# Performance work log

Measured on AMD Instinct MI355X. Metric: run time of the kernel, lower is better.

## Reference

```python
import jax, jax.numpy as jnp
from jax import lax

D_MODEL = 1024
BATCH = 32
SEQ = 2048
DEPTH = 1
DEC_BATCH = 2
DEC_SEQ = 16384

N_Q_HEADS = 8
N_KV_HEADS = 2
HEAD_DIM = 64
ATTN_WIDTH = N_Q_HEADS * HEAD_DIM
KV_WIDTH = N_KV_HEADS * HEAD_DIM
WINDOW = 128
BLOCK = 128
ROPE_THETA = 10000.0
LRU_WIDTH = 512
LRU_BLOCKS = 8
LRU_BLOCK_DIM = LRU_WIDTH // LRU_BLOCKS
LRU_C = 8.0
CONV_WIDTH = 4
CONV_LEFT = 2
MIX_WIDTH = ATTN_WIDTH + LRU_WIDTH
IN_WIDTH = ATTN_WIDTH + 2 * KV_WIDTH + 2 * LRU_WIDTH
PEER_HEADS = 8
PEER_NKEYS = 128
PEER_EXPERTS = PEER_NKEYS * PEER_NKEYS
PEER_DKEY = 256
PEER_HALF = PEER_DKEY // 2
PEER_TOPK = 16
PEER_CHUNK = 128
PLE_DIM = 256
EPS = 1e-6


def rms_norm(x, g):
    xf = x.astype(jnp.float32)
    y = xf * lax.rsqrt(jnp.mean(xf * xf, axis=-1, keepdims=True) + EPS)
    return (y * g.astype(jnp.float32)).astype(x.dtype)


def apply_rope(t):
    seq = t.shape[1]
    half = HEAD_DIM // 2
    inv_freq = ROPE_THETA ** (-jnp.arange(half, dtype=jnp.float32) / half)
    ang = jnp.arange(seq, dtype=jnp.float32)[:, None] * inv_freq[None, :]
    cos = jnp.cos(ang)[None, :, None, :]
    sin = jnp.sin(ang)[None, :, None, :]
    tf = t.astype(jnp.float32)
    t1, t2 = tf[..., :half], tf[..., half:]
    return jnp.concatenate([t1 * cos - t2 * sin, t2 * cos + t1 * sin], axis=-1).astype(t.dtype)


def banded_window_attention(q, k, v, sink):
    b, s = q.shape[0], q.shape[1]
    nb = s // BLOCK
    grp = N_Q_HEADS // N_KV_HEADS
    qb = q.astype(jnp.float32).reshape(b, nb, BLOCK, N_KV_HEADS, grp, HEAD_DIM)

    def bands(t):
        tp = jnp.pad(t.astype(jnp.float32), ((0, 0), (BLOCK, BLOCK), (0, 0), (0, 0)))
        tp = tp.reshape(b, nb + 2, BLOCK, N_KV_HEADS, HEAD_DIM)
        return jnp.concatenate([tp[:, :-2], tp[:, 1:-1], tp[:, 2:]], axis=2)

    kb = bands(k)
    vb = bands(v)
    scores = jnp.einsum('bnqkgd,bnckd->bnkgqc', qb, kb) * (HEAD_DIM ** -0.5)
    qpos = jnp.arange(nb)[:, None] * BLOCK + jnp.arange(BLOCK)[None, :]
    kpos = (jnp.arange(nb)[:, None] - 1) * BLOCK + jnp.arange(3 * BLOCK)[None, :]
    valid = ((jnp.abs(qpos[:, :, None] - kpos[:, None, :]) <= WINDOW)
             & (kpos[:, None, :] >= 0) & (kpos[:, None, :] < s))
    scores = jnp.where(valid[None, :, None, None], scores, -jnp.inf)
    sink_l = sink.astype(jnp.float32).reshape(N_KV_HEADS, grp)[None, None, :, :, None, None]
    m = jnp.maximum(jnp.max(scores, axis=-1, keepdims=True), sink_l)
    e = jnp.exp(scores - m)
    denom = jnp.sum(e, axis=-1, keepdims=True) + jnp.exp(sink_l - m)
    out = jnp.einsum('bnkgqc,bnckd->bnqkgd', e / denom, vb)
    return out.reshape(b, s, ATTN_WIDTH)


def centred_dwconv(x, w, bias):
    y = lax.conv_general_dilated(
        x, w[:, None, :].astype(x.dtype), window_strides=(1,),
        padding=[(CONV_LEFT, CONV_WIDTH - 1 - CONV_LEFT)],
        dimension_numbers=('NWC', 'WIO', 'NWC'), feature_group_count=LRU_WIDTH)
    return y + bias.astype(x.dtype)


def linear_combine(left, right):
    a_l, h_l = left
    a_r, h_r = right
    return a_l * a_r, a_r * h_l + h_r


def rglru_scan(xc, wa, ba, wx, bx, lam):
    b, s, _ = xc.shape
    xf = xc.astype(jnp.float32)
    xb = xf.reshape(b, s, LRU_BLOCKS, LRU_BLOCK_DIM)
    gate_r = jax.nn.sigmoid(jnp.einsum('bshi,hij->bshj', xb, wa.astype(jnp.float32)).reshape(b, s, LRU_WIDTH)
                            + ba.astype(jnp.float32))
    gate_i = jax.nn.sigmoid(jnp.einsum('bshi,hij->bshj', xb, wx.astype(jnp.float32)).reshape(b, s, LRU_WIDTH)
                            + bx.astype(jnp.float32))
    log_a = LRU_C * gate_r * jax.nn.log_sigmoid(lam.astype(jnp.float32))
    a = jnp.exp(log_a)
    u = jnp.sqrt(-jnp.expm1(2.0 * log_a)) * (gate_i * xf)
    _, h = lax.associative_scan(linear_combine, (a, u), axis=1)
    return h


def peer_ffn(x, wq, keys, u_tab, v_tab):
    b, s, d = x.shape
    xt = x.reshape(-1, PEER_CHUNK, d)

    def retrieve(xc):
        q = (xc @ wq).astype(jnp.float32).reshape(PEER_CHUNK, PEER_HEADS, 2, PEER_HALF)
        sub = jnp.einsum('thpd,hpkd->thpk', q, keys.astype(jnp.float32))
        sub_s, sub_i = lax.top_k(sub, PEER_TOPK)
        cand_s = (sub_s[:, :, 0, :, None] + sub_s[:, :, 1, None, :]).reshape(PEER_CHUNK, PEER_HEADS, -1)
        cand_i = (sub_i[:, :, 0, :, None] * PEER_NKEYS + sub_i[:, :, 1, None, :]).reshape(PEER_CHUNK, PEER_HEADS, -1)
        best_s, pos = lax.top_k(cand_s, PEER_TOPK)
        idx = jnp.take_along_axis(cand_i, pos, axis=-1)
        g = jax.nn.softmax(best_s, axis=-1)
        u_e = jnp.take(u_tab, idx, axis=0).astype(jnp.float32)
        act = jax.nn.gelu(jnp.einsum('td,thkd->thk', xc.astype(jnp.float32), u_e))
        v_e = jnp.take(v_tab, idx, axis=0).astype(jnp.float32)
        return jnp.einsum('thk,thkd->td', g * act, v_e).astype(xc.dtype)

    return lax.map(retrieve, xt).reshape(b, s, d)


def setup_inputs(seed: int = 0) -> dict:
    key = jax.random.key(seed)
    ks = jax.random.split(key, 26)
    nrm = jax.random.normal
    f32 = jnp.float32
    uu = jax.random.uniform(ks[13], (DEPTH, 2, LRU_WIDTH), f32, minval=0.9, maxval=0.999)
    a0 = uu ** (1.0 / LRU_C)
    lru_lambda = jnp.log(a0) - jnp.log1p(-a0)
    return {
        'x_prompt': nrm(ks[0], (BATCH, SEQ, D_MODEL), f32),
        'x_sample': nrm(ks[1], (DEC_BATCH, DEC_SEQ, D_MODEL), f32),
        'p_prompt': nrm(ks[2], (DEPTH, BATCH, SEQ, PLE_DIM), f32),
        'p_sample': nrm(ks[3], (DEPTH, DEC_BATCH, DEC_SEQ, PLE_DIM), f32),
        'mix_norm_g': 1.0 + 0.05 * nrm(ks[4], (DEPTH, D_MODEL), f32),
        'w_in': nrm(ks[5], (DEPTH, D_MODEL, IN_WIDTH), f32) * D_MODEL ** -0.5,
        'attn_sink': 0.5 * nrm(ks[6], (DEPTH, N_Q_HEADS), f32),
        'conv_w': 0.5 * nrm(ks[7], (DEPTH, CONV_WIDTH, LRU_WIDTH), f32),
        'conv_b': 0.01 * nrm(ks[8], (DEPTH, LRU_WIDTH), f32),
        'lru_wa': nrm(ks[9], (DEPTH, 2, LRU_BLOCKS, LRU_BLOCK_DIM, LRU_BLOCK_DIM), f32) * LRU_BLOCK_DIM ** -0.5,
        'lru_ba': 0.01 * nrm(ks[10], (DEPTH, 2, LRU_WIDTH), f32),
        'lru_wx': nrm(ks[11], (DEPTH, 2, LRU_BLOCKS, LRU_BLOCK_DIM, LRU_BLOCK_DIM), f32) * LRU_BLOCK_DIM ** -0.5,
        'lru_bx': 0.01 * nrm(ks[12], (DEPTH, 2, LRU_WIDTH), f32),
        'lru_lambda': lru_lambda,
        'attn_out_norm_g': 1.0 + 0.05 * nrm(ks[14], (DEPTH, ATTN_WIDTH), f32),
        'lru_out_norm_g': 1.0 + 0.05 * nrm(ks[15], (DEPTH, LRU_WIDTH), f32),
        'w_out': nrm(ks[16], (DEPTH, MIX_WIDTH, D_MODEL), f32) * MIX_WIDTH ** -0.5,
        'ffn_norm_g': 1.0 + 0.05 * nrm(ks[17], (DEPTH, D_MODEL), f32),
        'peer_wq': nrm(ks[18], (DEPTH, D_MODEL, PEER_HEADS * PEER_DKEY), f32) * D_MODEL ** -0.5,
        'peer_keys': nrm(ks[19], (DEPTH, PEER_HEADS, 2, PEER_NKEYS, PEER_HALF), f32) * PEER_HALF ** -0.5,
        'peer_u': nrm(ks[20], (DEPTH, PEER_EXPERTS, D_MODEL), f32) * D_MODEL ** -0.5,
        'peer_v': 0.3 * nrm(ks[21], (DEPTH, PEER_EXPERTS, D_MODEL), f32),
        'ple_norm_g': 1.0 + 0.05 * nrm(ks[22], (DEPTH, D_MODEL), f32),
        'ple_w_gate': nrm(ks[23], (DEPTH, D_MODEL, D_MODEL), f32) * D_MODEL ** -0.5,
        'ple_w_proj': nrm(ks[24], (DEPTH, PLE_DIM, D_MODEL), f32) * PLE_DIM ** -0.5,
        'final_norm_g': 1.0 + 0.05 * nrm(ks[25], (D_MODEL,), f32),
    }


def reference(x_prompt, x_sample, p_prompt, p_sample, mix_norm_g, w_in, attn_sink, conv_w, conv_b,
              lru_wa, lru_ba, lru_wx, lru_bx, lru_lambda, attn_out_norm_g, lru_out_norm_g, w_out,
              ffn_norm_g, peer_wq, peer_keys, peer_u, peer_v, ple_norm_g, ple_w_gate, ple_w_proj,
              final_norm_g):
    o1 = ATTN_WIDTH
    o2 = o1 + KV_WIDTH
    o3 = o2 + KV_WIDTH
    o4 = o3 + LRU_WIDTH

    def encoder(x, p):
        h = x
        b, s, _ = x.shape
        for l in range(DEPTH):
            xn = rms_norm(h, mix_norm_g[l])
            z = xn @ w_in[l]
            q, k, v, xr, gr = jnp.split(z, [o1, o2, o3, o4], axis=-1)
            q = apply_rope(q.reshape(b, s, N_Q_HEADS, HEAD_DIM))
            k = apply_rope(k.reshape(b, s, N_KV_HEADS, HEAD_DIM))
            v = v.reshape(b, s, N_KV_HEADS, HEAD_DIM)
            attn = banded_window_attention(q, k, v, attn_sink[l]).astype(h.dtype)
            xc = centred_dwconv(xr, conv_w[l], conv_b[l])
            h_fwd = rglru_scan(xc, lru_wa[l, 0], lru_ba[l, 0], lru_wx[l, 0], lru_bx[l, 0], lru_lambda[l, 0])
            h_bwd = jnp.flip(rglru_scan(jnp.flip(xc, axis=1), lru_wa[l, 1], lru_ba[l, 1], lru_wx[l, 1],
                                        lru_bx[l, 1], lru_lambda[l, 1]), axis=1)
            lru = (jax.nn.gelu(gr.astype(jnp.float32)) * (h_fwd + h_bwd)).astype(h.dtype)
            merged = jnp.concatenate([rms_norm(attn, attn_out_norm_g[l]), rms_norm(lru, lru_out_norm_g[l])], axis=-1)
            h = h + merged @ w_out[l]
            h = h + peer_ffn(rms_norm(h, ffn_norm_g[l]), peer_wq[l], peer_keys[l], peer_u[l], peer_v[l])
            gate = jax.nn.sigmoid(rms_norm(h, ple_norm_g[l]) @ ple_w_gate[l])
            h = h + gate * (p[l] @ ple_w_proj[l])
        return rms_norm(h, final_norm_g)

    y_prompt = encoder(x_prompt, p_prompt)
    y_sample = encoder(x_sample, p_sample)
    return (y_prompt, y_sample)
```

## Files before the change

kernel.hip:

```cpp
#include <hip/hip_runtime.h>
#include <hip/hip_cooperative_groups.h>
#include <cstdio>
#include <cstdint>
namespace cg = cooperative_groups;

typedef unsigned short bf16_t;
typedef __bf16 bf16x8 __attribute__((ext_vector_type(8)));
typedef __bf16 bf16x2v __attribute__((ext_vector_type(2)));
typedef float f32x4 __attribute__((ext_vector_type(4)));
typedef float f32x16 __attribute__((ext_vector_type(16)));
typedef float f32x2 __attribute__((ext_vector_type(2)));

constexpr int NT = 98304;
constexpr int NTP = 65536;
constexpr float EPS = 1e-6f;
constexpr int LDS_BYTES = 147456;
constexpr int NTHREADS = 512;
#define REP_GEMM 1
#define REP_MIX 1
#define REP_PEER 1

constexpr size_t MiB = 1ull << 20;
constexpr size_t OFF_R0 = 0;
constexpr size_t OFF_R1 = 192 * MiB;
// ... 449 lines not shown
#pragma unroll
                for (int i = 0; i < 16; ++i) {
                    const float pv = fexp(S[kb][i] - mn);
                    S[kb][i] = pv;
                    ps += pv;
                }
            l = l * alpha + ps;
#pragma unroll
            for (int i = 0; i < 16; ++i) { O0[i] *= alpha; O1[i] *= alpha; }
#pragma unroll
            for (int kb = 0; kb < 4; ++kb)
#pragma unroll
                for (int s2 = 0; s2 < 2; ++s2) {
                    uint4 pw;
                    pw.x = pk2(S[kb][8 * s2 + 0], S[kb][8 * s2 + 1]); pw.y = pk2(S[kb][8 * s2 + 2], S[kb][8 * s2 + 3]);
                    pw.z = pk2(S[kb][8 * s2 + 4], S[kb][8 * s2 + 5]); pw.w = pk2(S[kb][8 * s2 + 6], S[kb][8 * s2 + 7]);
                    const bf16x8 pf = __builtin_bit_cast(bf16x8, pw);
                    const bf16_t* vp = Vt + tl * 388 + ch * 128 + kb * 32 + 16 * s2 + 4 * half;
                    uint4 vw;
                    uint2 a0 = *(const uint2*)vp, a1 = *(const uint2*)(vp + 8);
                    vw.x = a0.x; vw.y = a0.y; vw.z = a1.x; vw.w = a1.y;
                    O0 = __builtin_amdgcn_mfma_f32_32x32x16_bf16(__builtin_bit_cast(bf16x8, vw), pf, O0, 0, 0, 0);
                    const bf16_t* vp1 = vp + 32 * 388;
                    a0 = *(const uint2*)vp1; a1 = *(const uint2*)(vp1 + 8);
                    vw.x = a0.x; vw.y = a0.y; vw.z = a1.x; vw.w = a1.y;
                    O1 = __builtin_amdgcn_mfma_f32_32x32x16_bf16(__builtin_bit_cast(bf16x8, vw), pf, O1, 0, 0, 0);
                }
        }
        const float lt = l + xor32(l, lane);
        const float inv = frcp(lt);
        bf16_t* op = AT + (size_t)(g0 + qrow) * 512 + hq * 64 + 4 * half;
#pragma unroll
        for (int i4 = 0; i4 < 4; ++i4) {
            f32x4 a, b;
#pragma unroll
            for (int q = 0; q < 4; ++q) { a[q] = O0[4 * i4 + q] * inv; b[q] = O1[4 * i4 + q] * inv; }
            st4bf(op + 8 * i4, a);
            st4bf(op + 32 + 8 * i4, b);
        }
    }
}

#define WAVE_LDS_FENCE() asm volatile("s_waitcnt lgkmcnt(0)" ::: "memory")
template <bool FINAL>
__device__ __forceinline__ void lru_unit(const P& p, char* shm, int blk, const int wv) {
    char* ws = p.ws;
    int c, nc; tile_seq(blk, c, nc);
    const int g0 = blk * 128;
    const int seq_lo = g0 - c * 128, seq_hi = seq_lo + nc * 128;
    const int tid = opaque_tid(wv), w = wv, lane = tid & 63, half = lane >> 5, tl = lane & 31;
    float* abuf = (float*)shm + w * (2 * 32 * 68);
    float* ubuf = abuf + 32 * 68;
    bf16_t* xt = (bf16_t*)abuf;
    float* ssq = (float*)(shm + 139264);
    const bf16_t* XR = (const bf16_t*)(ws + OFF_XR);
    const bf16_t* GR = (const bf16_t*)(ws + OFF_GR);
    const bf16_t* LW = (const bf16_t*)(ws + OFF_LW);
    const float* LS = (const float*)(ws + OFF_LS);
    float* AGG = (float*)(ws + OFF_AGG);
    bf16_t* HF = (bf16_t*)(ws + OFF_HF);
    bf16_t* MRG = (bf16_t*)(ws + OFF_MRG);
    const int chn = w * 64 + lane;
    __syncthreads();
    if (FINAL) {
        if (tid < 32) ssq[tid] = 0.f;
        __syncthreads();
    }
    for (int dir = 0; dir < 2; ++dir) {
        float h = 0.f, Ap = 1.f;
        if (FINAL) {
            if (dir == 0) {
                for (int cc = 0; cc < c; ++cc) {
                    const int tile = blk - c + cc;
                    const float A_ = AGG[(size_t)(tile * 2 + 0) * 1024 + chn], H_ = AGG[(size_t)(tile * 2 + 0) * 1024 + 512 + chn];
                    h = A_ * h + H_;
                }
            } else {
                for (int cc = nc - 1; cc > c; --cc) {
                    const int tile = blk - c + cc;
                    const float A_ = AGG[(size_t)(tile * 2 + 1) * 1024 + chn], H_ = AGG[(size_t)(tile * 2 + 1) * 1024 + 512 + chn];
                    h = A_ * h + H_;
                }
            }
        }
        for (int ibi = 0; ibi < 4; ++ibi) {
            const int ib = dir ? 3 - ibi : ibi;
            const int t0 = g0 + ib * 32;
            WAVE_LDS_FENCE();
#pragma unroll
            for (int i = 0; i < 5; ++i) {
                const int rowi = (lane >> 3) + 8 * i;
                const int tt = t0 - 2 + rowi;
                uint4 v = make_uint4(0u, 0u, 0u, 0u);
                if (tt >= seq_lo && tt < seq_hi) v = *(const uint4*)(XR + (size_t)tt * 512 + w * 64 + (lane & 7) * 8);
                uint2* d = (uint2*)(xt + rowi * 68 + (lane & 7) * 8);
                d[0] = make_uint2(v.x, v.y); d[1] = make_uint2(v.z, v.w);
            }
            WAVE_LDS_FENCE();
            float xcv[4][8];
#pragma unroll
            for (int ks = 0; ks < 4; ++ks)
#pragma unroll
                for (int grp = 0; grp < 2; ++grp) {
                    const int cl = 16 * ks + 8 * grp + 4 * half;
                    const int cb4 = w * 64 + cl;
                    f32x4 a = *(const f32x4*)(p.conv_b + cb4);
#pragma unroll
                    for (int j = 0; j < 4; ++j) {
                        const f32x4 xv = ld4bf(xt + (tl + j) * 68 + cl);
                        const f32x4 wv4 = *(const f32x4*)(p.conv_w + j * 512 + cb4);
                        a += wv4 * xv;
                    }
#pragma unroll
                    for (int q = 0; q < 4; ++q) xcv[ks][grp * 4 + q] = a[q];
                }
            bf16x8 xb[4];
#pragma unroll
            for (int ks = 0; ks < 4; ++ks) {
                uint4 pw;
                pw.x = pk2(xcv[ks][0], xcv[ks][1]); pw.y = pk2(xcv[ks][2], xcv[ks][3]);
                pw.z = pk2(xcv[ks][4], xcv[ks][5]); pw.w = pk2(xcv[ks][6], xcv[ks][7]);
                xb[ks] = __builtin_bit_cast(bf16x8, pw);
            }
            WAVE_LDS_FENCE();
#pragma unroll
            for (int cb = 0; cb < 2; ++cb) {
                f32x16 aa, ax;
#pragma unroll
                for (int i = 0; i < 16; ++i) { aa[i] = 0.f; ax[i] = 0.f; }
#pragma unroll
                for (int ks = 0; ks < 4; ++ks) {
                    const bf16x8 wa = *(const bf16x8*)(LW + ((size_t)((((dir * 2 + 0) * 8 + w) * 2 + cb) * 4 + ks) * 64 + lane) * 8);
                    const bf16x8 wx = *(const bf16x8*)(LW + ((size_t)((((dir * 2 + 1) * 8 + w) * 2 + cb) * 4 + ks) * 64 + lane) * 8);
                    aa = __builtin_amdgcn_mfma_f32_32x32x16_bf16(wa, xb[ks], aa, 0, 0, 0);
                    ax = __builtin_amdgcn_mfma_f32_32x32x16_bf16(wx, xb[ks], ax, 0, 0, 0);
                }
#pragma unroll
                for (int r4 = 0; r4 < 4; ++r4) {
                    const int j0 = cb * 32 + 8 * r4 + 4 * half;
                    const int ch4 = w * 64 + j0;
                    const f32x4 ba4 = *(const f32x4*)(p.lru_ba + dir * 512 + ch4);
                    const f32x4 bx4 = *(const f32x4*)(p.lru_bx + dir * 512 + ch4);
                    const f32x4 ls4 = *(const f32x4*)(LS + dir * 512 + ch4);
                    f32x4 av, uv;
#pragma unroll
                    for (int q = 0; q < 4; ++q) {
                        const int r = 4 * r4 + q;
                        const float xcval = xcv[2 * cb + (r4 >> 1)][4 * (r4 & 1) + q];
                        const float rgate = sigmoidf_(aa[r] + ba4[q]);
                        const float igate = sigmoidf_(ax[r] + bx4[q]);
                        const float la = 8.f * rgate * ls4[q];
                        av[q] = fexp(la);
                        uv[q] = fsqrt(fmaxf(0.f, 1.f - av[q] * av[q])) * igate * xcval;
                    }
                    *(f32x4*)(abuf + tl * 68 + j0) = av;
                    *(f32x4*)(ubuf + tl * 68 + j0) = uv;
                }
            }
            WAVE_LDS_FENCE();
            float val[32];
#pragma unroll
            for (int tt = 0; tt < 32; ++tt) {
                const int tloc = dir ? 31 - tt : tt;
                const float a = abuf[tloc * 68 + lane], u = ubuf[tloc * 68 + lane];
                h = a * h + u;
                Ap *= a;
                if (FINAL) {
                    const size_t off = (size_t)(t0 + tloc) * 512 + chn;
                    if (dir == 0) {
                        HF[off] = (bf16_t)(pk2(h, 0.f) & 0xffff);
                    } else {
                        const float hf = bf1(HF[off]);
                        const float gg = bf1(GR[off]);
                        const float v = gg * (hf + h);
                        val[tt] = v;
                        abuf[tloc * 68 + lane] = v;
                    }
                }
            }
            if (FINAL && dir == 1) {
                WAVE_LDS_FENCE();
                {
                    float s = 0.f;
#pragma unroll
                    for (int q = 0; q < 8; ++q) {
                        const f32x4 v4 = *(const f32x4*)(abuf + tl * 68 + half * 32 + q * 4);
                        s += v4[0] * v4[0] + v4[1] * v4[1] + v4[2] * v4[2] + v4[3] * v4[3];
                    }
                    atomicAdd(&ssq[tl], s);
                }
                __syncthreads();
#pragma unroll
                for (int tt = 0; tt < 32; ++tt) {
                    const int tloc = 31 - tt;
                    const float rs = frsq(ssq[tloc] * (1.f / 512.f) + EPS);
                    MRG[(size_t)(t0 + tloc) * 1024 + 512 + chn] = (bf16_t)(pk2(val[tt] * rs, 0.f) & 0xffff);
                }
                __syncthreads();
                if (tid < 32) ssq[tid] = 0.f;
                __syncthreads();
            }
        }
        if (!FINAL) {
            AGG[(size_t)(blk * 2 + dir) * 1024 + chn] = Ap;
            AGG[(size_t)(blk * 2 + dir) * 1024 + 512 + chn] = h;
        }
    }
}

__device__ __forceinline__ void score_unit(const P& p, char* shm, int unit, const int wv) {
    char* ws = p.ws;
    const int sp = unit & 15, tg = unit >> 4;
    const int tid = opaque_tid(wv), w = tid >> 6, lane = tid & 63, fr = lane & 15, fq = lane >> 4;
    bf16_t* KL = (bf16_t*)shm;
    const bf16_t* KEYS = (const bf16_t*)(ws + OFF_KEYS) + (size_t)sp * 16384;
    const bf16_t* QP = (const bf16_t*)(ws + OFF_QP);
    float* SUBS = (float*)(ws + OFF_SUBS);
    __syncthreads();
    for (int i = tid; i < 2048; i += NTHREADS) {
        const int r = i >> 4, cpart = i & 15;
        *(uint4*)(KL + r * 136 + cpart * 8) = *(const uint4*)(KEYS + r * 128 + cpart * 8);
    }
    __syncthreads();
    for (int tt = 0; tt < 8; ++tt) {
        const int gb = (tg * 8 + tt) * 128 + w * 16;
        bf16x8 af[4];
#pragma unroll
        for (int ks = 0; ks < 4; ++ks) af[ks] = *(const bf16x8*)(QP + (size_t)(gb + fr) * 2048 + sp * 128 + ks * 32 + fq * 8);
        float v[4][8];
#pragma unroll
        for (int nb = 0; nb < 8; ++nb) {
            f32x4 acc = {0.f, 0.f, 0.f, 0.f};
#pragma unroll
            for (int ks = 0; ks < 4; ++ks) {
                const bf16x8 bf = *(const bf16x8*)(KL + (nb * 16 + fr) * 136 + ks * 32 + fq * 8);
                acc = __builtin_amdgcn_mfma_f32_16x16x32_bf16(af[ks], bf, acc, 0, 0, 0);
            }
#pragma unroll
            for (int i = 0; i < 4; ++i) v[i][nb] = __uint_as_float((__float_as_uint(acc[i]) & ~127u) | (unsigned)(nb * 16 + fr));
        }
        float keep[4] = {0.f, 0.f, 0.f, 0.f};
        for (int r = 0; r < 16; ++r) {
#pragma unroll
            for (int i = 0; i < 4; ++i) {
                float lm = v[i][0];
#pragma unroll
                for (int nb = 1; nb < 8; ++nb) lm = fmaxf(lm, v[i][nb]);
                const float rm = row_max16(lm);
                keep[i] = (fr == r) ? rm : keep[i];
#pragma unroll
                for (int nb = 0; nb < 8; ++nb) v[i][nb] = (v[i][nb] == rm) ? -INFINITY : v[i][nb];
            }
        }
#pragma unroll
        for (int i = 0; i < 4; ++i) SUBS[(size_t)(gb + 4 * fq + i) * 256 + sp * 16 + fr] = keep[i];
    }
}

__device__ __forceinline__ void phase_stage2(const P& p, const int wv) {
    char* ws = p.ws;
    const float* SUBS = (const float*)(ws + OFF_SUBS);
    int* PIDX = (int*)(ws + OFF_PIDX);
    float* PS = (float*)(ws + OFF_PS);
    const int gtid = blockIdx.x * NTHREADS + opaque_tid(wv), gstride = gridDim.x * NTHREADS;
    for (int idx = gtid; idx < NT * 8; idx += gstride) {
        const int tok = idx >> 3, hh = idx & 7;
        const float* s0p = SUBS + (size_t)tok * 256 + hh * 32;
        const float* s1p = s0p + 16;
        float s0[16], s1[16];
#pragma unroll
        for (int i = 0; i < 4; ++i) {
            const f32x4 a = *(const f32x4*)(s0p + 4 * i), b = *(const f32x4*)(s1p + 4 * i);
#pragma unroll
            for (int q = 0; q < 4; ++q) { s0[4 * i + q] = a[q]; s1[4 * i + q] = b[q]; }
        }
        float L[16];
#pragma unroll
        for (int i = 0; i < 16; ++i) L[i] = -INFINITY;
#pragma unroll
        for (int a = 0; a < 16; ++a)
#pragma unroll
            for (int b = 0; b < 16; ++b) {
                if ((a + 1) * (b + 1) <= 16) {
                    float nv = __uint_as_float((__float_as_uint(s0[a] + s1[b]) & ~255u) | (unsigned)(a * 16 + b));
#pragma unroll
                    for (int i = 0; i < 16; ++i) {
                        const float hi = fmaxf(L[i], nv);
                        nv = fminf(L[i], nv);
                        L[i] = hi;
                    }
                }
            }
        int ids[16];
#pragma unroll
        for (int k = 0; k < 16; ++k) {
            const unsigned code = __float_as_uint(L[k]) & 255u;
            const unsigned i0 = __float_as_uint(s0p[code >> 4]) & 127u;
            const unsigned i1 = __float_as_uint(s1p[code & 15]) & 127u;
            ids[k] = (int)(i0 * 128 + i1);
        }
        int* pi = PIDX + (size_t)tok * 128;
        f32x4* pf = (f32x4*)(PS + (size_t)tok * 128 + hh * 16);
#pragma unroll
        for (int k = 0; k < 16; ++k) pi[(k & 7) * 16 + hh * 2 + (k >> 3)] = ids[k];
#pragma unroll
        for (int i = 0; i < 4; ++i) pf[i] = f32x4{L[4 * i], L[4 * i + 1], L[4 * i + 2], L[4 * i + 3]};
    }
}

__device__ __forceinline__ void unpack8(const uint4 w, float* f) {
    f[0] = bflo(w.x); f[1] = bfhi(w.x); f[2] = bflo(w.y); f[3] = bfhi(w.y);
    f[4] = bflo(w.z); f[5] = bfhi(w.z); f[6] = bflo(w.w); f[7] = bfhi(w.w);
}
__device__ __forceinline__ unsigned xcc_id() { return (unsigned)__builtin_amdgcn_s_getreg((3 << 11) | 20) & 0xFu; }
__device__ __forceinline__ float dpp_ror8(float v) {
    return __int_as_float(__builtin_amdgcn_update_dpp(0, __float_as_int(v), 0x128, 0xf, 0xf, true));
}
__device__ __forceinline__ float swz_x4(float v) { return __int_as_float(__builtin_amdgcn_ds_swizzle(__float_as_int(v), 0x101F)); }
__device__ __forceinline__ float swz_x16(float v) { return __int_as_float(__builtin_amdgcn_ds_swizzle(__float_as_int(v), 0x401F)); }

template <int PASS>
__device__ __forceinline__ void gather_item(const P& p, const int s, const int chunk, const int w, const int lane) {
    char* ws = p.ws;
    const bf16_t* H1B = (const bf16_t*)(ws + OFF_H1B);
    const int* PIDX = (const int*)(ws + OFF_PIDX);
    const int i8 = lane & 7, gq = lane >> 3;
    for (int j = 0; j < 8; ++j) {
        const int tok = chunk * 64 + w * 8 + j;
        int ids[16];
        {
            const int4* ip = (const int4*)(PIDX + (size_t)tok * 128 + gq * 16);
#pragma unroll
            for (int k = 0; k < 4; ++k) { const int4 t = ip[k]; ids[4 * k] = t.x; ids[4 * k + 1] = t.y; ids[4 * k + 2] = t.z; ids[4 * k + 3] = t.w; }
        }
        if (PASS == 0) {
            const unsigned char* UT = (const unsigned char*)(ws + OFF_UT) + (size_t)s * (16384 * 128) + i8 * 16;
            bf16_t* PART = (bf16_t*)(ws + OFF_PART);
            float xs[16];
            {
                const uint4* hp = (const uint4*)(H1B + (size_t)tok * 1024 + s * 128 + i8 * 16);
                const uint4 a = hp[0], b = hp[1];
                unpack8(a, xs); unpack8(b, xs + 8);
            }
            uint4 uu[16];
#pragma unroll
            for (int it = 0; it < 16; ++it) uu[it] = *(const uint4*)(UT + ((size_t)ids[it] << 7));
            float d[16];
#pragma unroll
            for (int it = 0; it < 16; ++it) {
                const unsigned wd[4] = {uu[it].x, uu[it].y, uu[it].z, uu[it].w};
                f32x2 d2 = {0.f, 0.f};
#pragma unroll
                for (int q = 0; q < 4; ++q) {
                    const f32x2 lo = __builtin_amdgcn_cvt_pk_f32_fp8((int)wd[q], false);
                    const f32x2 hi = __builtin_amdgcn_cvt_pk_f32_fp8((int)wd[q], true);
                    const f32x2 xlo = {xs[q * 4 + 0], xs[q * 4 + 1]};
                    const f32x2 xhi = {xs[q * 4 + 2], xs[q * 4 + 3]};
                    d2 = lo * xlo + d2;
                    d2 = hi * xhi + d2;
                }
                d[it] = d2.x + d2.y;
            }
            const bool b0 = (lane & 1) != 0, b1 = (lane & 2) != 0, b2 = (lane & 4) != 0;
            float t8[8], t4[4], t2[2];
#pragma unroll
            for (int q = 0; q < 8; ++q) {
                const float keep = b0 ? d[8 + q] : d[q], send = b0 ? d[q] : d[8 + q];
                t8[q] = keep + dppf(send, 0);
            }
#pragma unroll
            for (int q = 0; q < 4; ++q) {
                const float keep = b1 ? t8[4 + q] : t8[q], send = b1 ? t8[q] : t8[4 + q];
                t4[q] = keep + dppf(send, 1);
            }
#pragma unroll
            for (int q = 0; q < 2; ++q) {
                const float keep = b2 ? t4[2 + q] : t4[q], send = b2 ? t4[q] : t4[2 + q];
                t2[q] = keep + swz_x4(send);
            }
            *(unsigned*)(PART + ((size_t)tok * 8 + s) * 128 + gq * 16 + 2 * i8) = pk2(t2[0], t2[1]);
        } else {
            const unsigned char* VT = (const unsigned char*)(ws + OFF_VT) + (size_t)s * (16384 * 128) + i8 * 16;
            const float* WGT = (const float*)(ws + OFF_WGT);
            bf16_t* H2B = (bf16_t*)(ws + OFF_H2B);
            float* SSQ3 = (float*)(ws + OFF_SSQ3);
            float wg[16];
            {
                const f32x4* wp = (const f32x4*)(WGT + (size_t)tok * 128 + gq * 16);
#pragma unroll
                for (int k = 0; k < 4; ++k) { const f32x4 t = wp[k]; wg[4 * k] = t[0]; wg[4 * k + 1] = t[1]; wg[4 * k + 2] = t[2]; wg[4 * k + 3] = t[3]; }
            }
            uint4 vv[16];
#pragma unroll
            for (int it = 0; it < 16; ++it) vv[it] = *(const uint4*)(VT + ((size_t)ids[it] << 7));
            f32x2 acc[8];
#pragma unroll
            for (int q = 0; q < 8; ++q) acc[q] = f32x2{0.f, 0.f};
#pragma unroll
            for (int it = 0; it < 16; ++it) {
                const unsigned wd[4] = {vv[it].x, vv[it].y, vv[it].z, vv[it].w};
                const f32x2 w2 = {wg[it], wg[it]};
#pragma unroll
                for (int q = 0; q < 4; ++q) {
                    const f32x2 lo = __builtin_amdgcn_cvt_pk_f32_fp8((int)wd[q], false);
                    const f32x2 hi = __builtin_amdgcn_cvt_pk_f32_fp8((int)wd[q], true);
                    acc[2 * q] = lo * w2 + acc[2 * q];
                    acc[2 * q + 1] = hi * w2 + acc[2 * q + 1];
                }
            }
            float a16[16];
#pragma unroll
            for (int q = 0; q < 8; ++q) { a16[2 * q] = acc[q].x; a16[2 * q + 1] = acc[q].y; }
            const bool b5 = (lane & 32) != 0, b4 = (lane & 16) != 0, b3 = (lane & 8) != 0;
            float t8[8], t4[4], t2[2];
#pragma unroll
            for (int q = 0; q < 8; ++q) {
                const float keep = b5 ? a16[8 + q] : a16[q], send = b5 ? a16[q] : a16[8 + q];
                t8[q] = keep + xor32(send, lane);
            }
#pragma unroll
            for (int q = 0; q < 4; ++q) {
                const float keep = b4 ? t8[4 + q] : t8[q], send = b4 ? t8[q] : t8[4 + q];
                t4[q] = keep + swz_x16(send);
            }
#pragma unroll
            for (int q = 0; q < 2; ++q) {
                const float keep = b3 ? t4[2 + q] : t4[q], send = b3 ? t4[q] : t4[2 + q];
                t2[q] = keep + dpp_ror8(send);
            }
            const int dloc = s * 128 + i8 * 16 + (b5 ? 8 : 0) + (b4 ? 4 : 0) + (b3 ? 2 : 0);
            const unsigned hw = *(const unsigned*)(H1B + (size_t)tok * 1024 + dloc);
            const float o0 = bflo(hw) + t2[0], o1 = bfhi(hw) + t2[1];
            *(unsigned*)(H2B + (size_t)tok * 1024 + dloc) = pk2(o0, o1);
            const float sq = wave_sum(o0 * o0 + o1 * o1);
            if (lane == 0) atomicAdd(SSQ3 + tok, sq);
        }
    }
}

template <int PASS>
__device__ __forceinline__ void phase_gather_sliced(const P& p, char* shm, const int wv) {
    const int tid = opaque_tid(wv), w = wv, lane = tid & 63;
    unsigned* q = (unsigned*)(p.ws + OFF_CTL) + 16 + PASS * 8;
    volatile int* sh = (volatile int*)(shm + 139392);
    const int home = (int)(xcc_id() & 7u);
    constexpr int NCH = NT / 64;
    for (int k = 0; k < 8; ++k) {
        const int s = (home + k) & 7;
        __syncthreads();
        if (tid == 0) sh[0] = (int)__hip_atomic_fetch_add(q + s, 1u, __ATOMIC_RELAXED, __HIP_MEMORY_SCOPE_AGENT);
        __syncthreads();
        int cur = sh[0];
        while (cur < NCH) {
            __syncthreads();
            if (tid == 0) sh[0] = (int)__hip_atomic_fetch_add(q + s, 1u, __ATOMIC_RELAXED, __HIP_MEMORY_SCOPE_AGENT);
            gather_item<PASS>(p, s, cur, w, lane);
            __syncthreads();
            cur = sh[0];
        }
    }
}

__device__ __forceinline__ void phase_gather_mid(const P& p, const int wv) {
    char* ws = p.ws;
    const int tid = opaque_tid(wv), w = wv, lane = tid & 63;
    const int gw = blockIdx.x * 8 + w, nw = gridDim.x * 8;
    const bf16_t* H1B = (const bf16_t*)(ws + OFF_H1B);
    const bf16_t* PART = (const bf16_t*)(ws + OFF_PART);
    const float* PS = (const float*)(ws + OFF_PS);
    float* WGT = (float*)(ws + OFF_WGT);
    for (int tok = gw; tok < NT; tok += nw) {
        const uint4* hp = (const uint4*)(H1B + (size_t)tok * 1024);
        float xf[16];
        unpack8(hp[lane], xf); unpack8(hp[64 + lane], xf + 8);
        float s = 0.f;
#pragma unroll
        for (int i = 0; i < 16; ++i) s += xf[i] * xf[i];
        s = wave_sum(s);
        const float rs2 = frsq(s * (1.f / 1024.f) + EPS);
        float wout[2];
        int pos[2];
#pragma unroll
        for (int hsel = 0; hsel < 2; ++hsel) {
            const int e = lane + 64 * hsel;
            const int it = e >> 3, gq = e & 7;
            const int hi3 = it >> 1;
            const int i8 = ((hi3 >> 2) & 1) | (hi3 & 2) | ((hi3 & 1) << 2);
            const int ppos = gq * 16 + 2 * i8 + (it & 1);
            float d = 0.f;
#pragma unroll
            for (int sl = 0; sl < 8; ++sl) d += bf1(PART[((size_t)tok * 8 + sl) * 128 + ppos]);
            const float sc = PS[(size_t)tok * 128 + e] * rs2;
            const float m = row_max16(sc);
            const float pe = fexp(sc - m);
            const float g = pe * frcp(row_sum16(pe));
            wout[hsel] = g * gelu_tanh(d * rs2 * (1.f / 64.f)) * 0.125f;
            pos[hsel] = gq * 16 + it;
        }
        WGT[(size_t)tok * 128 + pos[0]] = wout[0];
        WGT[(size_t)tok * 128 + pos[1]] = wout[1];
    }
}

__global__ void __launch_bounds__(NTHREADS, 2) mega(P p) {
    extern __shared__ __attribute__((aligned(1024))) char shm[];
    cg::grid_group grid = cg::this_grid();
    char* ws = p.ws;
    const int wv = __builtin_amdgcn_readfirstlane((int)(threadIdx.x >> 6));
    const int w = wv;
    const int gw = blockIdx.x * 8 + w, nw = gridDim.x * 8;
    unsigned* bar_cnt = (unsigned*)(ws + OFF_CTL);

    phase_prep(p, wv);
    grid.sync();
    for (int rp = 0; rp < REP_GEMM; ++rp) phase_inproj(p, shm, wv);
    grid_bar(bar_cnt, (unsigned)(1 * gridDim.x), wv);
    for (int rp = 0; rp < REP_MIX; ++rp)
    for (int u = blockIdx.x; u < 1536 + 768; u += gridDim.x) {
        if (u < 1536) attn_unit(p, shm, u, wv); else lru_unit<false>(p, shm, u - 1536, wv);
    }
    grid_bar(bar_cnt, (unsigned)(2 * gridDim.x), wv);
    for (int rp = 0; rp < REP_MIX; ++rp)
    for (int u = blockIdx.x; u < 768; u += gridDim.x) lru_unit<true>(p, shm, u, wv);
    {
        const bf16_t* AT = (const bf16_t*)(ws + OFF_AT);
        bf16_t* MRG = (bf16_t*)(ws + OFF_MRG);
        const int lane = opaque_tid(wv) & 63;
        for (int tok = gw; tok < NT; tok += nw) {
            const uint4 a = ((const uint4*)(AT + (size_t)tok * 512))[lane];
            float f[8];
            unpack8(a, f);
            float s = 0.f;
#pragma unroll
            for (int i = 0; i < 8; ++i) s += f[i] * f[i];
            s = wave_sum(s);
            const float rs = frsq(s * (1.f / 512.f) + EPS);
            uint4 o;
            o.x = pk2(f[0] * rs, f[1] * rs); o.y = pk2(f[2] * rs, f[3] * rs); o.z = pk2(f[4] * rs, f[5] * rs); o.w = pk2(f[6] * rs, f[7] * rs);
            ((uint4*)(MRG + (size_t)tok * 1024))[lane] = o;
        }
    }
    grid_bar(bar_cnt, (unsigned)(3 * gridDim.x), wv);
    {
        const bf16_t* MRG = (const bf16_t*)(ws + OFF_MRG);
        const bf16_t* W = (const bf16_t*)(ws + OFF_WOUT);
        bf16_t* H1B = (bf16_t*)(ws + OFF_H1B);
        const float *xp = p.x_p, *xs = p.x_s;
        auto epi = [=](int row, int col, f32x4 v0, f32x4 v1) {
            const float* xr = (row < NTP ? xp + (size_t)row * 1024 : xs + (size_t)(row - NTP) * 1024) + col;
            const f32x4 x0 = *(const f32x4*)xr, x1 = *(const f32x4*)(xr + 16);
            bf16_t* dst = H1B + (size_t)row * 1024 + col;
            st4bf(dst, v0 + x0); st4bf(dst + 16, v1 + x1);
        };
        int pm, pn;
        for (int rp = 0; rp < REP_GEMM; ++rp)
        for (int i = 0; gemm_next(i, 4, 384 * 4, pm, pn); ++i) gemm_tile(MRG, W, 1024, pm * 256, pn * 256, shm, wv, epi);
    }
    grid_bar(bar_cnt, (unsigned)(4 * gridDim.x), wv);
    {
        const bf16_t* H1B = (const bf16_t*)(ws + OFF_H1B);
        const bf16_t* W = (const bf16_t*)(ws + OFF_WQ);
        bf16_t* QP = (bf16_t*)(ws + OFF_QP);
        auto epi = [=](int row, int col, f32x4 v0, f32x4 v1) {
            bf16_t* dst = QP + (size_t)row * 2048 + col;
            st4bf(dst, v0); st4bf(dst + 16, v1);
        };
        int pm, pn;
        for (int rp = 0; rp < REP_GEMM; ++rp)
        for (int i = 0; gemm_next(i, 8, 384 * 8, pm, pn); ++i) gemm_tile(H1B, W, 1024, pm * 256, pn * 256, shm, wv, epi);
    }
    grid_bar(bar_cnt, (unsigned)(5 * gridDim.x), wv);
    for (int rp = 0; rp < REP_PEER; ++rp)
    for (int u = blockIdx.x; u < 1536; u += gridDim.x) score_unit(p, shm, u, wv);
    grid_bar(bar_cnt, (unsigned)(6 * gridDim.x), wv);
    phase_stage2(p, wv);
    grid_bar(bar_cnt, (unsigned)(7 * gridDim.x), wv);
    phase_gather_sliced<0>(p, shm, wv);
    grid_bar(bar_cnt, (unsigned)(8 * gridDim.x), wv);
    phase_gather_mid(p, wv);
    grid_bar(bar_cnt, (unsigned)(9 * gridDim.x), wv);
    phase_gather_sliced<1>(p, shm, wv);
    grid_bar(bar_cnt, (unsigned)(10 * gridDim.x), wv);
    {
        const bf16_t* H2B = (const bf16_t*)(ws + OFF_H2B);
        const bf16_t* WG = (const bf16_t*)(ws + OFF_WG);
        const bf16_t* PB = (const bf16_t*)(ws + OFF_PB);
        const bf16_t* WP = (const bf16_t*)(ws + OFF_WP);
        const float* SSQ3 = (const float*)(ws + OFF_SSQ3);
        bf16_t* G = (bf16_t*)(ws + OFF_G);
        bf16_t* H3 = (bf16_t*)(ws + OFF_H3);
        auto epi_g = [=](int row, int col, f32x4 v0, f32x4 v1) {
            const float rs = frsq(SSQ3[row] * (1.f / 1024.f) + EPS);
            f32x4 a, b;
#pragma unroll
            for (int j = 0; j < 4; ++j) { a[j] = sigmoidf_(v0[j] * rs); b[j] = sigmoidf_(v1[j] * rs); }
            bf16_t* dst = G + (size_t)row * 1024 + col;
            st4bf(dst, a); st4bf(dst + 16, b);
        };
        auto epi_p = [=](int row, int col, f32x4 v0, f32x4 v1) {
            const size_t off = (size_t)row * 1024 + col;
            const f32x4 g0 = ld4bf(G + off), g1 = ld4bf(G + off + 16);
            const f32x4 h0 = ld4bf(H2B + off), h1 = ld4bf(H2B + off + 16);
            st4bf(H3 + off, h0 + g0 * v0); st4bf(H3 + off + 16, h1 + g1 * v1);
        };
        int pm, pn;
        for (int rp = 0; rp < REP_GEMM; ++rp)
        for (int i = 0; gemm_next(i, 4, 384 * 4, pm, pn); ++i) gemm_tile(H2B, WG, 1024, pm * 256, pn * 256, shm, wv, epi_g);
        for (int rp = 0; rp < REP_GEMM; ++rp)
        for (int i = 0; gemm_next(i, 4, 384 * 4, pm, pn); ++i) gemm_tile(PB, WP, 256, pm * 256, pn * 256, shm, wv, epi_p);
    }
    grid_bar(bar_cnt, (unsigned)(11 * gridDim.x), wv);
    {
        const bf16_t* H3 = (const bf16_t*)(ws + OFF_H3);
        const int lane = opaque_tid(wv) & 63;
        for (int tok = gw; tok < NT; tok += nw) {
            const uint2* hp = (const uint2*)(H3 + (size_t)tok * 1024);
            float f[16];
            float s = 0.f;
#pragma unroll
            for (int j = 0; j < 4; ++j) {
                const uint2 a = hp[lane + 64 * j];
                f[4 * j] = bflo(a.x); f[4 * j + 1] = bfhi(a.x); f[4 * j + 2] = bflo(a.y); f[4 * j + 3] = bfhi(a.y);
            }
#pragma unroll
            for (int i = 0; i < 16; ++i) s += f[i] * f[i];
            s = wave_sum(s);
            const float rs = frsq(s * (1.f / 1024.f) + EPS);
            float4* op = (float4*)(p.out + (size_t)tok * 1024);
#pragma unroll
            for (int j = 0; j < 4; ++j) {
                const float4 g = ((const float4*)p.fin_g)[lane + 64 * j];
                float4 o;
                o.x = f[4 * j] * rs * g.x; o.y = f[4 * j + 1] * rs * g.y; o.z = f[4 * j + 2] * rs * g.z; o.w = f[4 * j + 3] * rs * g.w;
                op[lane + 64 * j] = o;
            }
        }
    }
}

extern "C" void kernel_launch(void* const* d_in, const int* in_sizes, int n_in, void* d_out, int out_size, void* d_ws, size_t ws_size,
                              hipStream_t stream) {
    static int grid = 0;
    if (grid == 0) {
        if (n_in != 26 || ws_size < WS_END) {
            fprintf(stderr, "kernel_launch: unexpected n_in %d or ws_size %zu (< %zu)\n", n_in, ws_size, (size_t)WS_END);
            grid = -1;
            return;
        }
        int dev = 0, cus = 0, per_cu = 0;
        hipGetDevice(&dev);
        hipDeviceGetAttribute(&cus, hipDeviceAttributeMultiprocessorCount, dev);
        hipFuncSetAttribute((const void*)mega, hipFuncAttributeMaxDynamicSharedMemorySize, LDS_BYTES);
        hipOccupancyMaxActiveBlocksPerMultiprocessor(&per_cu, (const void*)mega, NTHREADS, LDS_BYTES);
        if (per_cu < 1) { fprintf(stderr, "kernel_launch: occupancy query says %d blocks/CU\n", per_cu); per_cu = 1; }
        grid = cus * 1;
        (void)hipGetLastError();
    }
    if (grid < 0) return;
    if (hipMemsetAsync((char*)d_ws + OFF_CTL, 0, 256, stream) != hipSuccess) fprintf(stderr, "kernel_launch: memset failed\n");
    P p{};
    const float** pp = (const float**)&p;
    for (int i = 0; i < 26; ++i) pp[i] = (const float*)d_in[i];
    p.out = (float*)d_out;
    p.ws = (char*)d_ws;
    void* args[] = {&p};
    hipError_t e = hipLaunchCooperativeKernel((const void*)mega, dim3(grid), dim3(NTHREADS), args, LDS_BYTES, stream);
    if (e != hipSuccess) fprintf(stderr, "cooperative launch failed: %s (grid %d)\n", hipGetErrorString(e), grid);
}
```

Baseline: 6.463 ms.

## Software-pipeline PEER expert gathers across tokens and relayout index/weight buffers

Splits the templated PEER gather into separate up-projection and down-projection routines. Each routine double-buffers the fp8 expert row loads, prefetching the next half-row and the next token's indices, activations and weights while the current one is being computed. Scheduling barriers pin this order in place. The index, partial-sum and weight buffers are also given a new layout with a simpler position mapping that matches the new per-lane ownership. This is meant to hide gather latency behind the dot-product maths, at the cost of higher register pressure that could lower occupancy.

```diff
diff --git a/kernel.hip b/kernel.hip
--- a/kernel.hip
+++ b/kernel.hip
@@ -775,7 +775,7 @@
         int* pi = PIDX + (size_t)tok * 128;
         f32x4* pf = (f32x4*)(PS + (size_t)tok * 128 + hh * 16);
 #pragma unroll
-        for (int k = 0; k < 16; ++k) pi[(k & 7) * 16 + hh * 2 + (k >> 3)] = ids[k];
+        for (int k = 0; k < 16; ++k) pi[k * 8 + hh] = ids[k];
 #pragma unroll
         for (int i = 0; i < 4; ++i) pf[i] = f32x4{L[4 * i], L[4 * i + 1], L[4 * i + 2], L[4 * i + 3]};
     }
@@ -792,37 +792,46 @@
 __device__ __forceinline__ float swz_x4(float v) { return __int_as_float(__builtin_amdgcn_ds_swizzle(__float_as_int(v), 0x101F)); }
 __device__ __forceinline__ float swz_x16(float v) { return __int_as_float(__builtin_amdgcn_ds_swizzle(__float_as_int(v), 0x401F)); }
 
-template <int PASS>
-__device__ __forceinline__ void gather_item(const P& p, const int s, const int chunk, const int w, const int lane) {
+__device__ __forceinline__ void gather_item_a(const P& p, const int s, const int chunk, const int w, const int lane) {
     char* ws = p.ws;
     const bf16_t* H1B = (const bf16_t*)(ws + OFF_H1B);
     const int* PIDX = (const int*)(ws + OFF_PIDX);
+    bf16_t* PART = (bf16_t*)(ws + OFF_PART);
     const int i8 = lane & 7, gq = lane >> 3;
+    const unsigned char* UT = (const unsigned char*)(ws + OFF_UT) + (size_t)s * (16384 * 128) + i8 * 16;
+    const bool b0 = (lane & 1) != 0, b1 = (lane & 2) != 0, b2 = (lane & 4) != 0;
+    const int tok0 = chunk * 64 + w * 8;
+    int4 idA[4], idB[4];
+    uint4 UU[2][8], XQ[2][2];
+#define LD_IDS(di, tk) do { const int4* ip_ = (const int4*)(PIDX + (size_t)(tk) * 128 + gq * 16); \
+        _Pragma("unroll") for (int q_ = 0; q_ < 4; ++q_) di[q_] = ip_[q_]; } while (0)
+#define LD_X(buf, tk) do { const uint4* hp_ = (const uint4*)(H1B + (size_t)(tk) * 1024 + s * 128 + i8 * 16); XQ[buf][0] = hp_[0]; XQ[buf][1] = hp_[1]; } while (0)
+#define LD_U(buf, ia, ib) do { const int e_[8] = {ia.x, ia.y, ia.z, ia.w, ib.x, ib.y, ib.z, ib.w}; \
+        _Pragma("unroll") for (int g_ = 0; g_ < 8; ++g_) UU[buf][g_] = *(const uint4*)(UT + ((size_t)e_[g_] << 7)); } while (0)
+    LD_IDS(idA, tok0);
+    LD_X(0, tok0);
+    LD_U(0, idA[0], idA[1]);
+    LD_IDS(idB, tok0 + 1);
+#pragma unroll
     for (int j = 0; j < 8; ++j) {
-        const int tok = chunk * 64 + w * 8 + j;
-        int ids[16];
-        {
-            const int4* ip = (const int4*)(PIDX + (size_t)tok * 128 + gq * 16);
-#pragma unroll
-            for (int k = 0; k < 4; ++k) { const int4 t = ip[k]; ids[4 * k] = t.x; ids[4 * k + 1] = t.y; ids[4 * k + 2] = t.z; ids[4 * k + 3] = t.w; }
-        }
-        if (PASS == 0) {
-            const unsigned char* UT = (const unsigned char*)(ws + OFF_UT) + (size_t)s * (16384 * 128) + i8 * 16;
-            bf16_t* PART = (bf16_t*)(ws + OFF_PART);
-            float xs[16];
-            {
-                const uint4* hp = (const uint4*)(H1B + (size_t)tok * 1024 + s * 128 + i8 * 16);
-                const uint4 a = hp[0], b = hp[1];
-                unpack8(a, xs); unpack8(b, xs + 8);
-            }
-            uint4 uu[16];
-#pragma unroll
-            for (int it = 0; it < 16; ++it) uu[it] = *(const uint4*)(UT + ((size_t)ids[it] << 7));
-            float d[16];
-#pragma unroll
-            for (int it = 0; it < 16; ++it) {
-                const unsigned wd[4] = {uu[it].x, uu[it].y, uu[it].z, uu[it].w};
-                f32x2 d2 = {0.f, 0.f};
+        const int tok = tok0 + j;
+        LD_U(1, idA[2], idA[3]);
+        if (j < 7) LD_X((j + 1) & 1, tok + 1);
+        __builtin_amdgcn_sched_barrier(0);
+        float xs[16];
+        unpack8(XQ[j & 1][0], xs); unpack8(XQ[j & 1][1], xs + 8);
+        float d[16];
+#pragma unroll
+        for (int hf = 0; hf < 2; ++hf) {
+            if (hf == 1) {
+                if (j < 7) LD_U(0, idB[0], idB[1]);
+                __builtin_amdgcn_sched_barrier(0);
+            }
+#pragma unroll
+            for (int g = 0; g < 8; ++g) {
+                const uint4 u4 = UU[hf][g];
+                const unsigned wd[4] = {u4.x, u4.y, u4.z, u4.w};
+                f32x2 d2 = {0.f, 0.f}, d3 = {0.f, 0.f};
 #pragma unroll
                 for (int q = 0; q < 4; ++q) {
                     const f32x2 lo = __builtin_amdgcn_cvt_pk_f32_fp8((int)wd[q], false);
@@ -830,49 +839,83 @@
                     const f32x2 xlo = {xs[q * 4 + 0], xs[q * 4 + 1]};
                     const f32x2 xhi = {xs[q * 4 + 2], xs[q * 4 + 3]};
                     d2 = lo * xlo + d2;
-                    d2 = hi * xhi + d2;
-                }
-                d[it] = d2.x + d2.y;
-            }
-            const bool b0 = (lane & 1) != 0, b1 = (lane & 2) != 0, b2 = (lane & 4) != 0;
-            float t8[8], t4[4], t2[2];
-#pragma unroll
-            for (int q = 0; q < 8; ++q) {
-                const float keep = b0 ? d[8 + q] : d[q], send = b0 ? d[q] : d[8 + q];
-                t8[q] = keep + dppf(send, 0);
-            }
-#pragma unroll
-            for (int q = 0; q < 4; ++q) {
-                const float keep = b1 ? t8[4 + q] : t8[q], send = b1 ? t8[q] : t8[4 + q];
-                t4[q] = keep + dppf(send, 1);
-            }
-#pragma unroll
-            for (int q = 0; q < 2; ++q) {
-                const float keep = b2 ? t4[2 + q] : t4[q], send = b2 ? t4[q] : t4[2 + q];
-                t2[q] = keep + swz_x4(send);
-            }
-            *(unsigned*)(PART + ((size_t)tok * 8 + s) * 128 + gq * 16 + 2 * i8) = pk2(t2[0], t2[1]);
-        } else {
-            const unsigned char* VT = (const unsigned char*)(ws + OFF_VT) + (size_t)s * (16384 * 128) + i8 * 16;
-            const float* WGT = (const float*)(ws + OFF_WGT);
-            bf16_t* H2B = (bf16_t*)(ws + OFF_H2B);
-            float* SSQ3 = (float*)(ws + OFF_SSQ3);
-            float wg[16];
-            {
-                const f32x4* wp = (const f32x4*)(WGT + (size_t)tok * 128 + gq * 16);
-#pragma unroll
-                for (int k = 0; k < 4; ++k) { const f32x4 t = wp[k]; wg[4 * k] = t[0]; wg[4 * k + 1] = t[1]; wg[4 * k + 2] = t[2]; wg[4 * k + 3] = t[3]; }
-            }
-            uint4 vv[16];
-#pragma unroll
-            for (int it = 0; it < 16; ++it) vv[it] = *(const uint4*)(VT + ((size_t)ids[it] << 7));
-            f32x2 acc[8];
-#pragma unroll
-            for (int q = 0; q < 8; ++q) acc[q] = f32x2{0.f, 0.f};
-#pragma unroll
-            for (int it = 0; it < 16; ++it) {
-                const unsigned wd[4] = {vv[it].x, vv[it].y, vv[it].z, vv[it].w};
-                const f32x2 w2 = {wg[it], wg[it]};
+                    d3 = hi * xhi + d3;
+                }
+                d[hf * 8 + g] = (d2.x + d2.y) + (d3.x + d3.y);
+            }
+        }
+        float t8[8], t4[4], t2[2];
+#pragma unroll
+        for (int q = 0; q < 8; ++q) {
+            const float keep = b0 ? d[8 + q] : d[q], send = b0 ? d[q] : d[8 + q];
+            t8[q] = keep + dppf(send, 0);
+        }
+#pragma unroll
+        for (int q = 0; q < 4; ++q) {
+            const float keep = b1 ? t8[4 + q] : t8[q], send = b1 ? t8[q] : t8[4 + q];
+            t4[q] = keep + dppf(send, 1);
+        }
+#pragma unroll
+        for (int q = 0; q < 2; ++q) {
+            const float keep = b2 ? t4[2 + q] : t4[q], send = b2 ? t4[q] : t4[2 + q];
+            t2[q] = keep + swz_x4(send);
+        }
+        const int itb = (b0 ? 8 : 0) + (b1 ? 4 : 0) + (b2 ? 2 : 0);
+        *(unsigned*)(PART + ((size_t)tok * 8 + s) * 128 + gq * 16 + itb) = pk2(t2[0], t2[1]);
+        if (j < 7) {
+#pragma unroll
+            for (int q = 0; q < 4; ++q) idA[q] = idB[q];
+        }
+        if (j < 6) LD_IDS(idB, tok + 2);
+    }
+#undef LD_IDS
+#undef LD_X
+#undef LD_U
+}
+
+__device__ __forceinline__ void gather_item_b(const P& p, const int s, const int chunk, const int w, const int lane) {
+    char* ws = p.ws;
+    const bf16_t* H1B = (const bf16_t*)(ws + OFF_H1B);
+    const int* PIDX = (const int*)(ws + OFF_PIDX);
+    const float* WGT = (const float*)(ws + OFF_WGT);
+    bf16_t* H2B = (bf16_t*)(ws + OFF_H2B);
+    float* SSQ3 = (float*)(ws + OFF_SSQ3);
+    const int i8 = lane & 7, gq = lane >> 3;
+    const unsigned char* VT = (const unsigned char*)(ws + OFF_VT) + (size_t)s * (16384 * 128) + i8 * 16;
+    const bool b5 = (lane & 32) != 0, b4 = (lane & 16) != 0, b3 = (lane & 8) != 0;
+    const int dloc = s * 128 + i8 * 16 + (b5 ? 8 : 0) + (b4 ? 4 : 0) + (b3 ? 2 : 0);
+    const int tok0 = chunk * 64 + w * 8;
+    int4 idA[4], idB[4];
+    f32x4 wgA[4], wgB[4];
+    uint4 VV[2][8];
+#define LD_IW(di, dw, tk) do { const int4* ip_ = (const int4*)(PIDX + (size_t)(tk) * 128 + gq * 16); const f32x4* wp_ = (const f32x4*)(WGT + (size_t)(tk) * 128 + gq * 16); \
+        _Pragma("unroll") for (int q_ = 0; q_ < 4; ++q_) { di[q_] = ip_[q_]; dw[q_] = wp_[q_]; } } while (0)
+#define LD_V(buf, ia, ib) do { const int e_[8] = {ia.x, ia.y, ia.z, ia.w, ib.x, ib.y, ib.z, ib.w}; \
+        _Pragma("unroll") for (int g_ = 0; g_ < 8; ++g_) VV[buf][g_] = *(const uint4*)(VT + ((size_t)e_[g_] << 7)); } while (0)
+    LD_IW(idA, wgA, tok0);
+    LD_V(0, idA[0], idA[1]);
+    LD_IW(idB, wgB, tok0 + 1);
+#pragma unroll
+    for (int j = 0; j < 8; ++j) {
+        const int tok = tok0 + j;
+        LD_V(1, idA[2], idA[3]);
+        const unsigned hw = *(const unsigned*)(H1B + (size_t)tok * 1024 + dloc);
+        __builtin_amdgcn_sched_barrier(0);
+        f32x2 acc[8];
+#pragma unroll
+        for (int q = 0; q < 8; ++q) acc[q] = f32x2{0.f, 0.f};
+#pragma unroll
+        for (int hf = 0; hf < 2; ++hf) {
+            if (hf == 1) {
+                if (j < 7) LD_V(0, idB[0], idB[1]);
+                __builtin_amdgcn_sched_barrier(0);
+            }
+#pragma unroll
+            for (int g = 0; g < 8; ++g) {
+                const uint4 v4 = VV[hf][g];
+                const unsigned wd[4] = {v4.x, v4.y, v4.z, v4.w};
+                const float wsc = wgA[hf * 2 + (g >> 2)][g & 3];
+                const f32x2 w2 = {wsc, wsc};
 #pragma unroll
                 for (int q = 0; q < 4; ++q) {
                     const f32x2 lo = __builtin_amdgcn_cvt_pk_f32_fp8((int)wd[q], false);
@@ -881,34 +924,38 @@
                     acc[2 * q + 1] = hi * w2 + acc[2 * q + 1];
                 }
             }
-            float a16[16];
-#pragma unroll
-            for (int q = 0; q < 8; ++q) { a16[2 * q] = acc[q].x; a16[2 * q + 1] = acc[q].y; }
-            const bool b5 = (lane & 32) != 0, b4 = (lane & 16) != 0, b3 = (lane & 8) != 0;
-            float t8[8], t4[4], t2[2];
-#pragma unroll
-            for (int q = 0; q < 8; ++q) {
-                const float keep = b5 ? a16[8 + q] : a16[q], send = b5 ? a16[q] : a16[8 + q];
-                t8[q] = keep + xor32(send, lane);
-            }
-#pragma unroll
-            for (int q = 0; q < 4; ++q) {
-                const float keep = b4 ? t8[4 + q] : t8[q], send = b4 ? t8[q] : t8[4 + q];
-                t4[q] = keep + swz_x16(send);
-            }
-#pragma unroll
-            for (int q = 0; q < 2; ++q) {
-                const float keep = b3 ? t4[2 + q] : t4[q], send = b3 ? t4[q] : t4[2 + q];
-                t2[q] = keep + dpp_ror8(send);
-            }
-            const int dloc = s * 128 + i8 * 16 + (b5 ? 8 : 0) + (b4 ? 4 : 0) + (b3 ? 2 : 0);
-            const unsigned hw = *(const unsigned*)(H1B + (size_t)tok * 1024 + dloc);
-            const float o0 = bflo(hw) + t2[0], o1 = bfhi(hw) + t2[1];
-            *(unsigned*)(H2B + (size_t)tok * 1024 + dloc) = pk2(o0, o1);
-            const float sq = wave_sum(o0 * o0 + o1 * o1);
-            if (lane == 0) atomicAdd(SSQ3 + tok, sq);
-        }
-    }
+        }
+        float a16[16];
+#pragma unroll
+        for (int q = 0; q < 8; ++q) { a16[2 * q] = acc[q].x; a16[2 * q + 1] = acc[q].y; }
+        float t8[8], t4[4], t2[2];
+#pragma unroll
+        for (int q = 0; q < 8; ++q) {
+            const float keep = b5 ? a16[8 + q] : a16[q], send = b5 ? a16[q] : a16[8 + q];
+            t8[q] = keep + xor32(send, lane);
+        }
+#pragma unroll
+        for (int q = 0; q < 4; ++q) {
+            const float keep = b4 ? t8[4 + q] : t8[q], send = b4 ? t8[q] : t8[4 + q];
+            t4[q] = keep + swz_x16(send);
+        }
+#pragma unroll
+        for (int q = 0; q < 2; ++q) {
+            const float keep = b3 ? t4[2 + q] : t4[q], send = b3 ? t4[q] : t4[2 + q];
+            t2[q] = keep + dpp_ror8(send);
+        }
+        const float o0 = bflo(hw) + t2[0], o1 = bfhi(hw) + t2[1];
+        *(unsigned*)(H2B + (size_t)tok * 1024 + dloc) = pk2(o0, o1);
+        const float sq = wave_sum(o0 * o0 + o1 * o1);
+        if (lane == 0) atomicAdd(SSQ3 + tok, sq);
+        if (j < 7) {
+#pragma unroll
+            for (int q = 0; q < 4; ++q) { idA[q] = idB[q]; wgA[q] = wgB[q]; }
+        }
+        if (j < 6) LD_IW(idB, wgB, tok + 2);
+    }
+#undef LD_IW
+#undef LD_V
 }
 
 template <int PASS>
@@ -927,7 +974,7 @@
         while (cur < NCH) {
             __syncthreads();
             if (tid == 0) sh[0] = (int)__hip_atomic_fetch_add(q + s, 1u, __ATOMIC_RELAXED, __HIP_MEMORY_SCOPE_AGENT);
-            gather_item<PASS>(p, s, cur, w, lane);
+            if (PASS == 0) gather_item_a(p, s, cur, w, lane); else gather_item_b(p, s, cur, w, lane);
             __syncthreads();
             cur = sh[0];
         }
@@ -956,10 +1003,7 @@
 #pragma unroll
         for (int hsel = 0; hsel < 2; ++hsel) {
             const int e = lane + 64 * hsel;
-            const int it = e >> 3, gq = e & 7;
-            const int hi3 = it >> 1;
-            const int i8 = ((hi3 >> 2) & 1) | (hi3 & 2) | ((hi3 & 1) << 2);
-            const int ppos = gq * 16 + 2 * i8 + (it & 1);
+            const int ppos = (e & 15) * 8 + (e >> 4);
             float d = 0.f;
 #pragma unroll
             for (int sl = 0; sl < 8; ++sl) d += bf1(PART[((size_t)tok * 8 + sl) * 128 + ppos]);
@@ -968,7 +1012,7 @@
             const float pe = fexp(sc - m);
             const float g = pe * frcp(row_sum16(pe));
             wout[hsel] = g * gelu_tanh(d * rs2 * (1.f / 64.f)) * 0.125f;
-            pos[hsel] = gq * 16 + it;
+            pos[hsel] = ppos;
         }
         WGT[(size_t)tok * 128 + pos[0]] = wout[0];
         WGT[(size_t)tok * 128 + pos[1]] = wout[1];
```

New measurement: 6.063 ms. 1.07x faster.
